# Kernel tuning notes

Hardware: AMD Instinct MI355X
Metric: run time of the kernel (lower is better)

The kernel has to match this reference:

```python
import math
import jax
import jax.numpy as jnp
from jax import lax

D_MODEL = 1024
BATCH = 16
SEQ = 2048
DEPTH = 4

CTX_LEN = 256
GRID_W = 64
HEAD_DIM = 64
NA_HEADS = D_MODEL // (2 * HEAD_DIM)
NA_KH = 8
NA_KW = 16
DIFF_HEADS = D_MODEL // (4 * HEAD_DIM)
DIFF_VDIM = 2 * HEAD_DIM
GQA_Q_HEADS = D_MODEL // HEAD_DIM
GQA_KV_HEADS = 4
GQA_GROUP = GQA_Q_HEADS // GQA_KV_HEADS
D_FF = 2816
CONV_WIDTH = 3
Q_BLOCK = 128
ROPE_BASE = 10000.0
EPS = 1e-6
N_EVEN = (DEPTH + 1) // 2
N_ODD = DEPTH // 2
ALPHA = (2 * DEPTH) ** 0.25
BETA = (8 * DEPTH) ** -0.25
NA_W = NA_HEADS * HEAD_DIM
DIFF_W = DIFF_HEADS * 2 * HEAD_DIM
GQA_QW = GQA_Q_HEADS * HEAD_DIM
GQA_KW = GQA_KV_HEADS * HEAD_DIM


def layer_norm(x, g, b):
    xf = x.astype(jnp.float32)
    mu = jnp.mean(xf, -1, keepdims=True)
    var = jnp.mean(jnp.square(xf - mu), -1, keepdims=True)
    return ((xf - mu) * lax.rsqrt(var + EPS)).astype(x.dtype) * g + b


def rms_norm(x, g):
    xf = x.astype(jnp.float32)
    return (xf * lax.rsqrt(jnp.mean(xf * xf, -1, keepdims=True) + EPS)).astype(x.dtype) * g


def softmax_f32(s):
    return jax.nn.softmax(s.astype(jnp.float32), axis=-1)


def modulate(x, shift, scale):
    return x * (1.0 + scale) + shift


def heads(t, n):
    b, t_len, _ = t.shape
    return t.reshape(b, t_len, n, -1).transpose(0, 2, 1, 3)


def merge_heads(t):
    b, n, t_len, d = t.shape
    return t.transpose(0, 2, 1, 3).reshape(b, t_len, n * d)


def rope_2d_tables(n_tokens, dtype):
    n_freq = HEAD_DIM // 4
    inv = ROPE_BASE ** (-jnp.arange(n_freq, dtype=jnp.float32) / n_freq)
    t = jnp.arange(n_tokens)
    row = (t // GRID_W).astype(jnp.float32)
    col = (t % GRID_W).astype(jnp.float32)
    ar = row[:, None] * inv
    ac = col[:, None] * inv
    ang = jnp.concatenate([ar, ar, ac, ac], -1)
    return jnp.cos(ang).astype(dtype), jnp.sin(ang).astype(dtype)


def apply_rope_2d(x, cos, sin):
    x1, x2, x3, x4 = jnp.split(x, 4, axis=-1)
    rot = jnp.concatenate([-x2, x1, -x4, x3], -1)
    return x * cos + rot * sin


def block_attention(q, k, v, scale):
    b, hk, g, s, d = q.shape
    nb = s // Q_BLOCK
    qb = jnp.moveaxis(q.reshape(b, hk, g, nb, Q_BLOCK, d), 3, 0)

    def one_block(qi):
        p = softmax_f32(jnp.einsum('bhgqd,bhkd->bhgqk', qi, k).astype(jnp.float32) * scale)
        return jnp.einsum('bhgqk,bhkd->bhgqd', p.astype(v.dtype), v)

    out = lax.map(one_block, qb)
    return jnp.moveaxis(out, 0, 3).reshape(b, hk, g, s, v.shape[-1])


def diff_block_attention(q1, q2, k1, k2, v, lam, scale):
    b, h, s, d = q1.shape
    nb = s // Q_BLOCK

    def to_blocks(t):
        return jnp.moveaxis(t.reshape(b, h, nb, Q_BLOCK, d), 2, 0)

    def one_block(qs):
        a1, a2 = qs
        p1 = softmax_f32(jnp.einsum('bhqd,bhkd->bhqk', a1, k1).astype(jnp.float32) * scale)
        p2 = softmax_f32(jnp.einsum('bhqd,bhkd->bhqk', a2, k2).astype(jnp.float32) * scale)
        return jnp.einsum('bhqk,bhkd->bhqd', (p1 - lam * p2).astype(v.dtype), v)

    out = lax.map(one_block, (to_blocks(q1), to_blocks(q2)))
    return jnp.moveaxis(out, 0, 2).reshape(b, h, s, v.shape[-1])


def neighbourhood_attention(q, k, v, kc, vc, rpb, scale):
    b, h, s, d = q.shape
    rows = s // GRID_W
    kh = min(NA_KH, rows)
    r = jnp.arange(rows)
    c = jnp.arange(GRID_W)
    row_start = jnp.clip(r - kh // 2, 0, rows - kh)
    col_start = jnp.clip(c - NA_KW // 2, 0, GRID_W - NA_KW)
    col_ok = (c[None, :] >= col_start[:, None]) & (c[None, :] < col_start[:, None] + NA_KW)
    dc_idx = jnp.clip(c[None, :] - c[:, None] + NA_KW - 1, 0, 2 * NA_KW - 2)
    bias_col = jnp.where(col_ok, rpb[:, :, dc_idx].astype(jnp.float32), -jnp.inf)
    k_grid = k.reshape(b, h, rows, GRID_W, d)
    v_grid = v.reshape(b, h, rows, GRID_W, d)
    q_rows = jnp.moveaxis(q.reshape(b, h, rows, GRID_W, d), 2, 0)
    n_loc = kh * GRID_W

    def one_row(args):
        qr, ri, rs = args
        kr = lax.dynamic_slice_in_dim(k_grid, rs, kh, axis=2)
        vr = lax.dynamic_slice_in_dim(v_grid, rs, kh, axis=2)
        bias = bias_col[:, rs + jnp.arange(kh) - ri + NA_KH - 1]
        s_loc = jnp.einsum('bhqd,bhikd->bhqik', qr, kr).astype(jnp.float32) * scale \
            + jnp.transpose(bias, (0, 2, 1, 3))[None]
        s_ctx = jnp.einsum('bhqd,bhld->bhql', qr, kc).astype(jnp.float32) * scale
        p = softmax_f32(jnp.concatenate([s_loc.reshape(b, h, GRID_W, n_loc), s_ctx], -1)).astype(v.dtype)
        return (jnp.einsum('bhqk,bhkd->bhqd', p[..., :n_loc], vr.reshape(b, h, n_loc, d))
                + jnp.einsum('bhql,bhld->bhqd', p[..., n_loc:], vc))

    out = lax.map(one_row, (q_rows, r, row_start))
    return jnp.moveaxis(out, 0, 2).reshape(b, h, s, d)


def mixer_ab(h, hc, w_in, w_o, rpb, lam_vec, subln_g, lambda_init, rope, need_ctx):
    cos, sin = rope
    scale = HEAD_DIM ** -0.5
    lv = lam_vec.astype(jnp.float32)
    lam = jnp.exp(jnp.sum(lv[0] * lv[1])) - jnp.exp(jnp.sum(lv[2] * lv[3])) + lambda_init
    splits = [NA_W, 2 * NA_W, 3 * NA_W, 3 * NA_W + DIFF_W, 3 * NA_W + 2 * DIFF_W]

    def project(t):
        nq, nk, nv, dq, dk, dv = jnp.split(t @ w_in, splits, axis=-1)
        return (heads(nq, NA_HEADS), heads(nk, NA_HEADS), heads(nv, NA_HEADS),
                heads(dq, 2 * DIFF_HEADS), heads(dk, 2 * DIFF_HEADS), heads(dv, DIFF_HEADS))

    def diff_post(o):
        return rms_norm(o, subln_g) * (1.0 - lambda_init)

    def out_proj(na_o, diff_o):
        return jnp.concatenate([merge_heads(na_o), merge_heads(diff_o)], -1) @ w_o

    nq, nk, nv, dq, dk, dv = project(h)
    cnq, cnk, cnv, cdq, cdk, cdv = project(hc)
    na = neighbourhood_attention(nq, nk, nv, cnk, cnv, rpb, scale)
    dq = apply_rope_2d(dq, cos, sin)
    dk = apply_rope_2d(dk, cos, sin)
    k1 = jnp.concatenate([dk[:, 0::2], cdk[:, 0::2]], axis=2)
    k2 = jnp.concatenate([dk[:, 1::2], cdk[:, 1::2]], axis=2)
    v_all = jnp.concatenate([dv, cdv], axis=2)
    diff = diff_post(diff_block_attention(dq[:, 0::2], dq[:, 1::2], k1, k2, v_all, lam, scale))
    y = out_proj(na, diff)
    if not need_ctx:
        return y, None
    na_c = block_attention(cnq[:, :, None], cnk, cnv, scale)[:, :, 0]
    diff_c = diff_post(diff_block_attention(cdq[:, 0::2], cdq[:, 1::2], cdk[:, 0::2], cdk[:, 1::2], cdv, lam, scale))
    return y, out_proj(na_c, diff_c)


def mixer_c(h, hc, w_in, w_o, qk_g, rope, need_ctx):
    cos, sin = rope
    scale = HEAD_DIM ** -0.5

    def project(t):
        b, t_len, _ = t.shape
        q, k, v = jnp.split(t @ w_in, [GQA_QW, GQA_QW + GQA_KW], axis=-1)
        q = rms_norm(heads(q, GQA_Q_HEADS), qk_g[0]).reshape(b, GQA_KV_HEADS, GQA_GROUP, t_len, HEAD_DIM)
        k = rms_norm(heads(k, GQA_KV_HEADS), qk_g[1])
        return q, k, heads(v, GQA_KV_HEADS)

    def out_proj(o):
        b, _, _, t_len, _ = o.shape
        return merge_heads(o.reshape(b, GQA_Q_HEADS, t_len, HEAD_DIM)) @ w_o

    q, k, v = project(h)
    cq, ck, cv = project(hc)
    q = apply_rope_2d(q, cos, sin)
    k = apply_rope_2d(k, cos, sin)
    y = out_proj(block_attention(q, jnp.concatenate([k, ck], 2), jnp.concatenate([v, cv], 2), scale))
    if not need_ctx:
        return y, None
    return y, out_proj(block_attention(cq, ck, cv, scale))


def conv_ffn(h, w_up, conv_w, conv_b, w_down):
    t_len = h.shape[1]
    pad = CONV_WIDTH // 2
    up = jnp.pad(h @ w_up, ((0, 0), (pad, pad), (0, 0)))
    u = sum(up[:, j:j + t_len] * conv_w[j] for j in range(CONV_WIDTH)) + conv_b
    a, g = jnp.split(u, 2, axis=-1)
    return (jax.nn.gelu(g) * a) @ w_down


def setup_inputs(seed: int = 0) -> dict:
    key = jax.random.key(seed)
    ks = jax.random.split(key, 32)
    f32 = jnp.float32
    D = D_MODEL

    def nrm(k, shape, s):
        return jax.random.normal(k, shape, f32) * s

    sd = D ** -0.5
    return {
        'x': nrm(ks[0], (BATCH, SEQ, D), 1.0),
        'c': nrm(ks[1], (BATCH, D), 1.0),
        'ctx': nrm(ks[2], (BATCH, CTX_LEN, D), 1.0),
        'c_ctx': nrm(ks[3], (D,), 1.0),
        'w_ada': nrm(ks[4], (DEPTH, D, 6 * D), sd),
        'b_ada': nrm(ks[5], (DEPTH, 6 * D), 0.02),
        'ln_g': 1.0 + nrm(ks[6], (DEPTH, 2, D), 0.02),
        'ln_b': nrm(ks[7], (DEPTH, 2, D), 0.02),
        'w_in_ab': jnp.concatenate([
            nrm(ks[8], (N_EVEN, D, 2 * NA_W), sd),
            nrm(ks[9], (N_EVEN, D, NA_W), BETA * sd),
            nrm(ks[10], (N_EVEN, D, 2 * DIFF_W), sd),
            nrm(ks[11], (N_EVEN, D, DIFF_HEADS * DIFF_VDIM), BETA * sd)], axis=-1),
        'w_o_ab': nrm(ks[12], (N_EVEN, NA_W + DIFF_HEADS * DIFF_VDIM, D), BETA * sd),
        'na_rpb': nrm(ks[13], (N_EVEN, NA_HEADS, 2 * NA_KH - 1, 2 * NA_KW - 1), 0.1),
        'diff_lambda': nrm(ks[14], (N_EVEN, 4, HEAD_DIM), 0.1),
        'diff_subln': 1.0 + nrm(ks[15], (N_EVEN, DIFF_VDIM), 0.02),
        'w_in_c': jnp.concatenate([
            nrm(ks[16], (N_ODD, D, GQA_QW + GQA_KW), sd),
            nrm(ks[17], (N_ODD, D, GQA_KW), BETA * sd)], axis=-1),
        'w_o_c': nrm(ks[18], (N_ODD, GQA_QW, D), BETA * GQA_QW ** -0.5),
        'gqa_qk_norm': 1.0 + nrm(ks[19], (N_ODD, 2, HEAD_DIM), 0.02),
        'w_up': nrm(ks[20], (DEPTH, D, 2 * D_FF), BETA * sd),
        'conv_w': nrm(ks[21], (DEPTH, CONV_WIDTH, 2 * D_FF), CONV_WIDTH ** -0.5),
        'conv_b': nrm(ks[22], (DEPTH, 2 * D_FF), 0.02),
        'w_down': nrm(ks[23], (DEPTH, D_FF, D), BETA * D_FF ** -0.5),
    }


def reference(x, c, ctx, c_ctx, w_ada, b_ada, ln_g, ln_b, w_in_ab, w_o_ab, na_rpb, diff_lambda,
              diff_subln, w_in_c, w_o_c, gqa_qk_norm, w_up, conv_w, conv_b, w_down):
    rope = rope_2d_tables(x.shape[1], x.dtype)
    cond = jax.nn.silu(c)
    cond_ctx = jax.nn.silu(c_ctx)
    xc = ctx
    for l in range(DEPTH):
        need_ctx = l < DEPTH - 1
        mod = jnp.split((cond @ w_ada[l] + b_ada[l])[:, None, :], 6, axis=-1)
        mod_c = jnp.split(cond_ctx @ w_ada[l] + b_ada[l], 6, axis=-1)
        h = modulate(x, mod[0], mod[1])
        hc = modulate(xc, mod_c[0], mod_c[1])
        if l % 2 == 0:
            i = l // 2
            lambda_init = 0.8 - 0.6 * math.exp(-0.3 * l)
            y, yc = mixer_ab(h, hc, w_in_ab[i], w_o_ab[i], na_rpb[i], diff_lambda[i], diff_subln[i],
                             lambda_init, rope, need_ctx)
        else:
            i = l // 2
            y, yc = mixer_c(h, hc, w_in_c[i], w_o_c[i], gqa_qk_norm[i], rope, need_ctx)
        x = layer_norm(ALPHA * x + mod[2] * y, ln_g[l, 0], ln_b[l, 0])
        f = conv_ffn(modulate(x, mod[3], mod[4]), w_up[l], conv_w[l], conv_b[l], w_down[l])
        x = layer_norm(ALPHA * x + mod[5] * f, ln_g[l, 1], ln_b[l, 1])
        if need_ctx:
# ... rest of the reference not shown
```

## Files before the change

### kernel.hip

```cpp
#include <hip/hip_runtime.h>
#include <hip/hip_cooperative_groups.h>
#include <cstdio>
namespace cg = cooperative_groups;

#ifndef PROBE
#define PROBE 0
#endif
#ifndef USE_XCD_BARRIER
#define USE_XCD_BARRIER 1
#endif
#ifndef MK_MULTI
#define MK_MULTI 0
#endif

#define DI __device__ __forceinline__
typedef unsigned short u16;
typedef __attribute__((ext_vector_type(8))) __bf16 bf8;
typedef __attribute__((ext_vector_type(2))) __bf16 bf2;
typedef __attribute__((ext_vector_type(2))) float f2;
typedef __attribute__((ext_vector_type(16))) float f32x16;
typedef __attribute__((ext_vector_type(4))) _Float16 h4;
typedef __attribute__((ext_vector_type(8))) _Float16 h8;
typedef __attribute__((ext_vector_type(4))) unsigned u32x4;
typedef __attribute__((ext_vector_type(2))) unsigned u32x2;
// ... 96 lines not shown
    const unsigned old = xb_add(&bar[XB_XSUB(b.x)], 1u);
    const unsigned gen = old / nloc;
    if (old + 1u == (gen + 1u) * nloc) {
      __builtin_amdgcn_fence(__ATOMIC_RELEASE, "agent");
      asm volatile("s_waitcnt vmcnt(0)" ::: "memory");
      const unsigned og = xb_add(&bar[XB_TOP], 1u);
      const unsigned tg = og / nx;
      if (og + 1u == (tg + 1u) * nx) xb_add(&bar[XB_TOPGEN], 1u);
      else XB_SPIN(xb_ld(&bar[XB_TOPGEN]) == tg, bar);
      __builtin_amdgcn_fence(__ATOMIC_ACQUIRE, "agent");
      xb_add(&bar[XB_XGEN(b.x)], 1u);
      asm volatile("s_waitcnt vmcnt(0)" ::: "memory");
    } else {
      XB_SPIN(xb_ld(&bar[XB_XGEN(b.x)]) == gen, bar);
      __builtin_amdgcn_fence(__ATOMIC_ACQUIRE, "agent");
      asm volatile("s_waitcnt vmcnt(0)" ::: "memory");
    }
  }
  __syncthreads();
}

DI void phase0_mods(const Params& p, char* smem) {
  float* condS = (float*)smem;
  float* red = (float*)(smem + 17 * 512 * 4);
  float* mods = (float*)(p.ws + OFF_MODS);
  const int t = tid(), lane = t & 63, w = __builtin_amdgcn_readfirstlane(t >> 6);
  const int cq = t & 15, kg = t >> 4;
  for (int item = bid(); item < 4 * 96; item += gridDim.x) {
    const int l = item / 96, cb = item % 96;
    const int col = cb * 64 + cq * 4;
    float acc[17][4];
#pragma unroll
    for (int i = 0; i < 17; ++i) { acc[i][0] = 0.f; acc[i][1] = 0.f; acc[i][2] = 0.f; acc[i][3] = 0.f; }
    for (int kh = 0; kh < 2; ++kh) {
      __syncthreads();
      for (int e = t; e < 17 * 512; e += NTHR) {
        const int i = e >> 9, k = (e & 511) + kh * 512;
        const float v = (i < 16) ? p.c[i * 1024 + k] : p.c_ctx[k];
        condS[e] = v / (1.f + __expf(-v));
      }
      __syncthreads();
      const float* wp = p.w_ada + ((size_t)l * 1024 + kh * 512 + kg * 16) * 6144 + col;
#pragma unroll 2
      for (int kk = 0; kk < 16; ++kk) {
        const f32x4n wv = *(const f32x4n*)(wp + (size_t)kk * 6144);
#pragma unroll
        for (int i = 0; i < 17; ++i) {
          const float cv = condS[i * 512 + kg * 16 + kk];
          acc[i][0] += cv * wv.x; acc[i][1] += cv * wv.y; acc[i][2] += cv * wv.z; acc[i][3] += cv * wv.w;
        }
      }
    }
#pragma unroll
    for (int i = 0; i < 17; ++i)
#pragma unroll
      for (int j = 0; j < 4; ++j) {
        float v = acc[i][j];
        v += shx(v, lane, 16);
        v += shx(v, lane, 32);
        acc[i][j] = v;
      }
    __syncthreads();
    if (lane < 16) {
#pragma unroll
      for (int i = 0; i < 17; ++i)
#pragma unroll
        for (int j = 0; j < 4; ++j) red[(w * 17 + i) * 64 + cq * 4 + j] = acc[i][j];
    }
    __syncthreads();
    for (int e = t; e < 17 * 64; e += NTHR) {
      const int i = e >> 6, cc = e & 63;
      float s = 0.f;
#pragma unroll
      for (int ww = 0; ww < NWAVE; ++ww) s += red[(ww * 17 + i) * 64 + cc];
      mods[(size_t)(l * 17 + i) * 6144 + cb * 64 + cc] = s + p.b_ada[l * 6144 + cb * 64 + cc];
    }
  }
}

DI void transpose_tile(const float* __restrict__ src, int ldsrc, int k0, int c0, int c1, u16* __restrict__ dst, int lddst, int p0, float* tileS) {
  const int t = tid();
  __syncthreads();
  {
    const int n = (t & 15) * 4;
    const int col = (n < 32) ? (c0 + n) : (c1 + n - 32);
#pragma unroll
    for (int j = 0; j < 2; ++j) {
      const int kk = (t >> 4) + 32 * j;
      const f32x4n v = *(const f32x4n*)(src + (size_t)(k0 + kk) * ldsrc + col);
      tileS[kk * 65 + n + 0] = v.x; tileS[kk * 65 + n + 1] = v.y; tileS[kk * 65 + n + 2] = v.z; tileS[kk * 65 + n + 3] = v.w;
    }
  }
  __syncthreads();
  {
    const int kk2 = (t & 7) * 8;
    const int n2 = t >> 3;
    u32x4 o;
    o.x = pack2(tileS[(kk2 + 0) * 65 + n2], tileS[(kk2 + 1) * 65 + n2]);
    o.y = pack2(tileS[(kk2 + 2) * 65 + n2], tileS[(kk2 + 3) * 65 + n2]);
    o.z = pack2(tileS[(kk2 + 4) * 65 + n2], tileS[(kk2 + 5) * 65 + n2]);
    o.w = pack2(tileS[(kk2 + 6) * 65 + n2], tileS[(kk2 + 7) * 65 + n2]);
    *(u32x4*)(dst + (size_t)(p0 + n2) * lddst + k0 + kk2) = o;
  }
}

DI void phase0_weights(const Params& p, char* smem) {
  float* tileS = (float*)smem;
  for (int item = bid(); item < 11776; item += gridDim.x) {
    int it = item;
    if (it < 1536) {
      const int i = it / 768, r = it % 768, kt = r / 48, nt = r % 48;
      transpose_tile(p.w_in_ab + (size_t)i * 1024 * 3072, 3072, kt * 64, nt * 64, nt * 64 + 32,
                     (u16*)(p.ws + OFF_WIN_E) + (size_t)i * 3072 * 1024, 1024, nt * 64, tileS);
      continue;
    }
    it -= 1536;
    if (it < 768) {
      const int i = it / 384, r = it % 384, kt = r / 24, nt = r % 24;
      transpose_tile(p.w_in_c + (size_t)i * 1024 * 1536, 1536, kt * 64, nt * 64, nt * 64 + 32,
                     (u16*)(p.ws + OFF_WIN_O) + (size_t)i * 1536 * 1024, 1024, nt * 64, tileS);
      continue;
    }
    it -= 768;
    if (it < 1024) {
      const int l = it / 256, r = it % 256, kt = r / 16, nt = r % 16;
      const float* src = ((l & 1) ? p.w_o_c : p.w_o_ab) + (size_t)(l >> 1) * 1024 * 1024;
      transpose_tile(src, 1024, kt * 64, nt * 64, nt * 64 + 32, (u16*)(p.ws + OFF_WO) + (size_t)l * 1024 * 1024, 1024, nt * 64, tileS);
      continue;
    }
    it -= 1024;
    if (it < 5632) {
      const int l = it / 1408, r = it % 1408, kt = r / 88, pt = r % 88;
      const int ntile = pt >> 2, wn = pt & 3;
      const int c0 = ntile * 128 + wn * 32;
      transpose_tile(p.w_up + (size_t)l * 1024 * 5632, 5632, kt * 64, c0, c0 + 2816,
                     (u16*)(p.ws + OFF_WUP) + (size_t)l * 5632 * 1024, 1024, pt * 64, tileS);
      continue;
    }
    it -= 5632;
    {
      const int l = it / 704, r = it % 704, kt = r / 16, nt = r % 16;
      transpose_tile(p.w_down + (size_t)l * 2816 * 1024, 1024, kt * 64, nt * 64, nt * 64 + 32,
                     (u16*)(p.ws + OFF_WD) + (size_t)l * 1024 * 2816, 2816, nt * 64, tileS);
    }
  }
}

DI void phase0_misc(const Params& p) {
  if (bid() != 0) return;
  const int t = tid();
  f32x2n* rope = (f32x2n*)(p.ws + OFF_ROPE);
  for (int e = t; e < 1024; e += NTHR) {
    const int pos = e >> 4, f = e & 15;
    const float inv = ex2(-(float)f * 0.8304820237218406f);
    const float ang = (float)pos * inv;
    rope[e] = f32x2n{__cosf(ang), __sinf(ang)};
  }
  if (t < 2) {
    const float* lv = p.diff_lambda + t * 256;
    float s1 = 0.f, s2 = 0.f;
    for (int k = 0; k < 64; ++k) { s1 += lv[k] * lv[64 + k]; s2 += lv[128 + k] * lv[192 + k]; }
    const float li = (t == 0) ? 0.2f : 0.47071301834358393f;
    ((float*)(p.ws + OFF_LAM))[t] = __expf(s1) - __expf(s2) + li;
  }
}

DI void phase_prep(const Params& p, int l, int which) {
  const int t = tid(), lane = t & 63, w = __builtin_amdgcn_readfirstlane(t >> 6);
  const int rows = (which == 1 && l == 3) ? NLAT : NROWS;
  const bool raw = (which == 0 && l == 0);
  const float* mods = (const float*)(p.ws + OFF_MODS);
  const float* g = raw ? nullptr : (which == 0 ? p.ln_g + ((l - 1) * 2 + 1) * 1024 : p.ln_g + (l * 2) * 1024);
  const float* bb = raw ? nullptr : (which == 0 ? p.ln_b + ((l - 1) * 2 + 1) * 1024 : p.ln_b + (l * 2) * 1024);
  _Float16* X = (_Float16*)(p.ws + OFF_X);
  u16* H = (u16*)(p.ws + OFF_H);
  constexpr int NR = 2;
  const int nwv = gridDim.x * NWAVE;
  for (int Rb = bid() * NWAVE + w; Rb < rows; Rb += nwv * NR) {
    float v[NR][16];
    int RR[NR];
#pragma unroll
    for (int u = 0; u < NR; ++u) {
      const int R0 = Rb + u * nwv;
      RR[u] = R0 < rows ? R0 : Rb;
    }
    if (raw) {
#pragma unroll
      for (int u = 0; u < NR; ++u) {
        const int R = RR[u];
        const float* src = (R < NLAT) ? p.x + (size_t)R * 1024 : p.ctx + (size_t)(R - NLAT) * 1024;
#pragma unroll
        for (int q = 0; q < 2; ++q) {
          const f32x4n a = *(const f32x4n*)(src + q * 512 + lane * 8);
          const f32x4n b = *(const f32x4n*)(src + q * 512 + lane * 8 + 4);
          v[u][q * 8 + 0] = a.x; v[u][q * 8 + 1] = a.y; v[u][q * 8 + 2] = a.z; v[u][q * 8 + 3] = a.w;
          v[u][q * 8 + 4] = b.x; v[u][q * 8 + 5] = b.y; v[u][q * 8 + 6] = b.z; v[u][q * 8 + 7] = b.w;
        }
      }
    } else {
#pragma unroll
      for (int u = 0; u < NR; ++u)
#pragma unroll
        for (int q = 0; q < 2; ++q) {
          const h8 a = *(const h8*)(X + (size_t)RR[u] * 1024 + q * 512 + lane * 8);
#pragma unroll
          for (int j = 0; j < 8; ++j) v[u][q * 8 + j] = (float)a[j];
        }
      float s[NR], mean[NR], s2[NR], rstd[NR];
#pragma unroll
      for (int u = 0; u < NR; ++u) {
        s[u] = 0.f;
#pragma unroll
        for (int j = 0; j < 16; ++j) s[u] += v[u][j];
      }
#pragma unroll
      for (int o = 1; o < 64; o <<= 1)
#pragma unroll
        for (int u = 0; u < NR; ++u) s[u] += shx(s[u], lane, o);
#pragma unroll
      for (int u = 0; u < NR; ++u) {
        mean[u] = s[u] * (1.f / 1024.f);
        s2[u] = 0.f;
#pragma unroll
        for (int j = 0; j < 16; ++j) { const float d = v[u][j] - mean[u]; s2[u] += d * d; }
// ... 308 lines not shown
      const int tu = lat ? (R & 2047) : 2048 + ((R - NLAT) & 255);
      float v[2][16];
#pragma unroll
      for (int nb = 0; nb < 2; ++nb)
#pragma unroll
        for (int i = 0; i < 16; ++i) v[nb][i] = acc[nb][mb][i];
      if (do_norm) {
        float ss = 0.f;
#pragma unroll
        for (int nb = 0; nb < 2; ++nb)
#pragma unroll
          for (int i = 0; i < 16; ++i) ss += v[nb][i] * v[nb][i];
        ss += shx(ss, (h * 32 + r), 32);
        const float rs = rsqrtf(ss * (1.f / 64.f) + EPS);
#pragma unroll
        for (int nb = 0; nb < 2; ++nb)
#pragma unroll
          for (int ig = 0; ig < 4; ++ig) {
            const f32x4n gv = *(const f32x4n*)(gn + nb * 32 + ig * 8 + h * 4);
            v[nb][ig * 4 + 0] *= rs * gv.x; v[nb][ig * 4 + 1] *= rs * gv.y;
            v[nb][ig * 4 + 2] *= rs * gv.z; v[nb][ig * 4 + 3] *= rs * gv.w;
          }
      }
      if (do_rope && lat) {
#pragma unroll
        for (int nb = 0; nb < 2; ++nb) {
          const int pos = (nb == 0) ? (tu >> 6) : (tu & 63);
#pragma unroll
          for (int i = 0; i < 8; ++i) {
            const f32x2n cs = rope[pos * 16 + crow(i, h)];
            const float x1 = v[nb][i], x2 = v[nb][i + 8];
            v[nb][i] = x1 * cs.x - x2 * cs.y;
            v[nb][i + 8] = x2 * cs.x + x1 * cs.y;
          }
        }
      }
      const int tokl = (mb & 1) * 32 + r;
      if (kind == 2) {
#pragma unroll
        for (int nb = 0; nb < 2; ++nb)
#pragma unroll
          for (int i = 0; i < 16; ++i) slab[(nb * 32 + crow(i, h)) * 72 + tokl] = f2bf(v[nb][i]);
      } else {
#pragma unroll
        for (int nb = 0; nb < 2; ++nb)
#pragma unroll
          for (int ig = 0; ig < 4; ++ig) {
            u32x2 o;
            o.x = pack2(v[nb][ig * 4 + 0], v[nb][ig * 4 + 1]);
            o.y = pack2(v[nb][ig * 4 + 2], v[nb][ig * 4 + 3]);
            *(u32x2*)(slab + tokl * 72 + nb * 32 + ig * 8 + h * 4) = o;
          }
      }
      if (mb & 1) {
        asm volatile("s_waitcnt lgkmcnt(0)" ::: "memory");
        const int lane = h * 32 + r;
        const int R0 = row0 + wm * 128 + (mb >> 1) * 64;
        const bool lat0 = R0 < NLAT;
        const int b0 = lat0 ? (R0 >> 11) : ((R0 - NLAT) >> 8);
        const int tu0 = lat0 ? (R0 & 2047) : 2048 + ((R0 - NLAT) & 255);
#pragma unroll
        for (int j = 0; j < 8; ++j) {
          const int rowl = (lane >> 3) + 8 * j, ch = lane & 7;
          const u32x4 val = *(const u32x4*)(slab + rowl * 72 + ch * 8);
          u16* dp;
          if (kind == 2) dp = VT + ((size_t)b0 * nvr + dst + rowl) * T + tu0 + ch * 8;
          else if (kind == 0) dp = QO + (size_t)(R0 + rowl) * 1024 + dst + ch * 8;
          else dp = Kb + (((size_t)b0 * nkh + dst) * T + tu0 + rowl) * 64 + ch * 8;
          *(u32x4*)dp = val;
        }
      }
    }
    __syncthreads();
  }
};

DI float gelu_tanh(float g) {
  const float u = g * g;
  const float t = g * (-2.302208198f - 0.1029432397f * u);
  const float e = ex2(t);
  return g * __builtin_amdgcn_rcpf(1.f + e);
}

DI f32x2n gelu_tanh2(f32x2n g, f32x2n c1, f32x2n c2, f32x2n one) {
  const f32x2n u = g * g;
  const f32x2n t = g * (u * c2 + c1);
  f32x2n e = {ex2(t.x), ex2(t.y)};
  e = e + one;
  const f32x2n rr = {__builtin_amdgcn_rcpf(e.x), __builtin_amdgcn_rcpf(e.y)};
  return g * rr;
}

struct EpiUp {
  u16* act; const float* cw; const float* cb; int row0, Mrows, nt; float* edge; u16* ostage;
  DI void operator()(f32x16 (&acc)[2][4], int wm, int wn, int r, int h) {
    float* eb = edge + ((wm * 4 + wn) * 2) * 64;
    if (r == 0) {
#pragma unroll
      for (int nb = 0; nb < 2; ++nb)
#pragma unroll
        for (int i = 0; i < 16; ++i) eb[nb * 32 + crow(i, h)] = acc[nb][0][i];
    }
    if (r == 31) {
#pragma unroll
      for (int nb = 0; nb < 2; ++nb)
#pragma unroll
        for (int i = 0; i < 16; ++i) eb[64 + nb * 32 + crow(i, h)] = acc[nb][3][i];
    }
    __syncthreads();
    const float* ob = edge + (((wm ^ 1) * 4 + wn) * 2) * 64 + (wm == 0 ? 0 : 64);
    const int sp = (h << 5) | ((r - 1) & 31), sn = (h << 5) | ((r + 1) & 31);
    const int Rb = row0 + wm * 128 + r;
    u16* ost = ostage + (wm * 4 + wn) * (128 * 40);
    float kc1 = -2.302208198f, kc2 = -0.1029432397f, kone = 1.f;
    asm volatile("" : "+v"(kc1), "+v"(kc2), "+v"(kone));
    const f32x2n gc1 = {kc1, kc1}, gc2 = {kc2, kc2}, gone = {kone, kone};
    int pmi[4], nmi[4];
#pragma unroll
    for (int mb = 0; mb < 4; ++mb) {
      const int R = Rb + mb * 32;
      const bool lat = R < NLAT;
      const int tt = lat ? (R & 2047) : ((R - NLAT) & 255);
      pmi[mb] = (tt == 0) ? 0 : -1;
      nmi[mb] = (tt == (lat ? 2047 : 255)) ? 0 : -1;
    }
#pragma unroll
    for (int ig = 0; ig < 4; ++ig)
#pragma unroll
      for (int qp = 0; qp < 2; ++qp) {
        const int i0 = ig * 4 + qp * 2;
        float u[2][4][2];
        int xp[2][4], SPC[2][4], SNC[2][4];
#pragma unroll
        for (int nb = 0; nb < 2; ++nb)
#pragma unroll
          for (int mb = 0; mb < 4; ++mb) xp[nb][mb] = (int)pack2(acc[nb][mb][i0], acc[nb][mb][i0 + 1]);
#pragma unroll
        for (int nb = 0; nb < 2; ++nb)
#pragma unroll
          for (int mb = 0; mb < 4; ++mb) {
            SPC[nb][mb] = __builtin_amdgcn_ds_bpermute(sp << 2, xp[nb][mb]);
            SNC[nb][mb] = __builtin_amdgcn_ds_bpermute(sn << 2, xp[nb][mb]);
          }
        __builtin_amdgcn_sched_barrier(0);
#pragma unroll
        for (int nb = 0; nb < 2; ++nb) {
          const int eop = (int)pack2(ob[nb * 32 + crow(i0, h)], ob[nb * 32 + crow(i0 + 1, h)]);
          float w0[2], w1[2], w2[2], bz[2];
          {
            const int ff = nt * 128 + wn * 32 + crow(i0, h) + nb * DFF;
            const f32x2n a0 = *(const f32x2n*)(cw + ff), a1 = *(const f32x2n*)(cw + 2 * DFF + ff), a2 = *(const f32x2n*)(cw + 4 * DFF + ff),
                         a3 = *(const f32x2n*)(cb + ff);
            w0[0] = a0.x; w0[1] = a0.y; w1[0] = a1.x; w1[1] = a1.y; w2[0] = a2.x; w2[1] = a2.y; bz[0] = a3.x; bz[1] = a3.y;
          }
#pragma unroll
          for (int mb = 0; mb < 4; ++mb) {
            int pv = (r == 0) ? (mb > 0 ? SPC[nb][mb > 0 ? mb - 1 : 0] : eop) : SPC[nb][mb];
            int nv = (r == 31) ? (mb < 3 ? SNC[nb][mb < 3 ? mb + 1 : 3] : eop) : SNC[nb][mb];
            pv &= pmi[mb];
            nv &= nmi[mb];
            const float prev0 = __int_as_float(pv << 16), prev1 = __int_as_float(pv & 0xffff0000);
            const float next0 = __int_as_float(nv << 16), next1 = __int_as_float(nv & 0xffff0000);
            u[nb][mb][0] = w0[0] * prev0 + w1[0] * acc[nb][mb][i0] + w2[0] * next0 + bz[0];
            u[nb][mb][1] = w0[1] * prev1 + w1[1] * acc[nb][mb][i0 + 1] + w2[1] * next1 + bz[1];
          }
        }
#pragma unroll
        for (int mb = 0; mb < 4; ++mb)
        {
          const f32x2n gg = {u[1][mb][0], u[1][mb][1]}, aa = {u[0][mb][0], u[0][mb][1]};
          const f32x2n o2 = gelu_tanh2(gg, gc1, gc2, gone) * aa;
          *(unsigned*)(ost + (mb * 32 + r) * 40 + ig * 8 + h * 4 + qp * 2) = pack2(o2.x, o2.y);
        }
      }
    asm volatile("s_waitcnt lgkmcnt(0)" ::: "memory");
    const int lane = h * 32 + r;
#pragma unroll
    for (int j = 0; j < 8; ++j) {
      const int tk = (lane >> 2) + 16 * j, ch = lane & 3;
      const int tr = wm * 128 + tk;
      const int R = row0 + tr;
      const u32x4 v = *(const u32x4*)(ost + tk * 40 + ch * 8);
      if ((tr >= 1) && (tr <= 254) && (R >= 0) && (R < Mrows))
        *(u32x4*)(act + (size_t)R * DFF + nt * 128 + wn * 32 + ch * 8) = v;
    }
    __syncthreads();
  }
};

DI bool tile_map(int id, int NT, int MT, int& mt, int& nt) {
  const int x = id & 7, q = id >> 3;
  nt = q % NT;
  mt = (q / NT) * 8 + x;
  return mt < MT;
}

DI void phase_qkv(const Params& p, int l, char* smem) {
  const int odd = l & 1;
  const int NT = odd ? 6 : 12;
  const u16* W = odd ? (const u16*)(p.ws + OFF_WIN_O) + (size_t)(l >> 1) * 1536 * 1024 : (const u16*)(p.ws + OFF_WIN_E) + (size_t)(l >> 1) * 3072 * 1024;
  const u16* H = (const u16*)(p.ws + OFF_H);
  for (int tile = bid(); tile < 144 * NT; tile += gridDim.x) {
    int mt, nt;
    if (!tile_map(tile, NT, 144, mt, nt)) continue;
    EpiQKV e;
    e.odd = odd; e.row0 = mt * 256; e.ntile = nt;
    e.QO = (u16*)(p.ws + OFF_QO); e.Kb = (u16*)(p.ws + OFF_K); e.VT = (u16*)(p.ws + OFF_VT);
    e.rope = (const f32x2n*)(p.ws + OFF_ROPE);
    e.qkn = p.gqa_qk_norm + (l >> 1) * 128;
    e.ostage = (u16*)smem;
    gemm_tile<4>(H, 1024, mt * 256, NROWS, W + (size_t)nt * 256 * 1024, 1024, 1024, smem, e, tile);
  }
}

struct EpiNull {
  float* sink;
  DI void operator()(f32x16 (&acc)[2][4], int wm, int wn, int r, int h) {
    float s = 0.f;
#pragma unroll
    for (int nb = 0; nb < 2; ++nb)
#pragma unroll
      for (int mb = 0; mb < 4; ++mb)
#pragma unroll
        for (int i = 0; i < 16; ++i) s += acc[nb][mb][i];
    if (s == 123.456f) *sink = s;
  }
};
DI void phase_qkv_null(const Params& p, int l, char* smem) {
  const int odd = l & 1;
  const int NT = odd ? 6 : 12;
  const u16* W = odd ? (const u16*)(p.ws + OFF_WIN_O) + (size_t)(l >> 1) * 1536 * 1024 : (const u16*)(p.ws + OFF_WIN_E) + (size_t)(l >> 1) * 3072 * 1024;
  const u16* H = (const u16*)(p.ws + OFF_H);
  for (int tile = bid(); tile < 144 * NT; tile += gridDim.x) {
    int mt, nt;
    if (!tile_map(tile, NT, 144, mt, nt)) continue;
    EpiNull e;
    e.sink = (float*)(p.ws + OFF_LAM + 64);
    gemm_tile<4>(H, 1024, mt * 256, NROWS, W + (size_t)nt * 256 * 1024, 1024, 1024, smem, e, tile);
  }
}

template <int MB>
DI void phase_res_t(const Params& p, int l, int which, char* smem) {
  constexpr int TR = 64 * MB;
  const int rows = (l == 3) ? NLAT : NROWS;
  const int MT = rows / TR;
  const u16* A = which ? (const u16*)(p.ws + OFF_ACT) : (const u16*)(p.ws + OFF_QO);
  const int lda = which ? DFF : 1024, K = which ? DFF : 1024;
  const u16* W = which ? (const u16*)(p.ws + OFF_WD) + (size_t)l * 1024 * DFF : (const u16*)(p.ws + OFF_WO) + (size_t)l * 1024 * 1024;
  const float* gate = (const float*)(p.ws + OFF_MODS) + (size_t)l * 17 * 6144 + (which ? 5 : 2) * 1024;
  for (int tile = bid(); tile < MT * 4; tile += gridDim.x) {
    int mt, nt;
    if (!tile_map(tile, 4, MT, mt, nt)) continue;
    EpiRes<MB> e;
    e.X = (_Float16*)(p.ws + OFF_X); e.gate = gate; e.row0 = mt * TR; e.n0 = nt * 256; e.ostage = (u16*)smem;
    gemm_tile<MB>(A, lda, mt * TR, rows, W + (size_t)nt * 256 * K, K, K, smem, e, tile);
  }
}
DI void phase_res(const Params& p, int l, int which, char* smem) {
  if (l == 3) phase_res_t<4>(p, l, which, smem);
  else phase_res_t<3>(p, l, which, smem);
}

DI void phase_up(const Params& p, int l, char* smem) {
  const int rows = (l == 3) ? NLAT : NROWS;
  const int MT = (rows + 253) / 254;
  const int MTP = (MT + 7) & ~7;
  const u16* W = (const u16*)(p.ws + OFF_WUP) + (size_t)l * 5632 * 1024;
  const u16* H = (const u16*)(p.ws + OFF_H);
  for (int tile = bid(); tile < MT * 22; tile += gridDim.x) {
    const int mt = tile / 22, nt = tile - mt * 22;
    EpiUp e;
    e.act = (u16*)(p.ws + OFF_ACT); e.cw = p.conv_w + (size_t)l * 3 * 5632; e.cb = p.conv_b + (size_t)l * 5632;
    e.row0 = mt * 254 - 1; e.Mrows = rows; e.nt = nt; e.edge = (float*)(smem + 131072); e.ostage = (u16*)smem;
    gemm_tile<4>(H, 1024, mt * 254 - 1, rows, W + (size_t)nt * 256 * 1024, 1024, 1024, smem, e, tile);
  }
}

struct AttnArgs {
  u16* qo;
  const u16 *k1, *k2, *vt;
  int s0, n0, n1;
  const float* rpb;
  int rq0, us;
  float lam, oml;
  const float* subln;
};

template <int DV, int MODE>
DI void attn_item(const AttnArgs& a, char* smem) {
  u16* Ks1 = (u16*)smem;
  u16* Ks2 = (u16*)(smem + 9216);
  u16* Vs = (u16*)(smem + 18432);
  float* rpbS = (float*)(smem + 36864);
  const int t = tid(), lane = t & 63, w = __builtin_amdgcn_readfirstlane(t >> 6), r = lane & 31, h = lane >> 5;
  constexpr int NDV = DV / 32;
  constexpr int NVL = DV / 64;
  const int nt = a.n0 + a.n1;

  const int qrow = (MODE == 1) ? ((w & 3) * 32 + r) : (w * 32 + r);
  const int qcoff = (MODE == 1) ? ((w >> 2) * 64) : 0;
  u16* qp = a.qo + (size_t)qrow * 1024;
  bf8 qf[4];
#pragma unroll
  for (int ks = 0; ks < 4; ++ks) qf[ks] = *(const bf8*)(qp + qcoff + ks * 16 + h * 8);
  const u16* Ks = (MODE == 1 && (w >> 2)) ? Ks2 : Ks1;

  int rq = 0, qc = 0, cs = 0, rsw = 0;
  if (MODE == 2) {
    __syncthreads();
    for (int e = t; e < 15 * 32; e += NTHR) {
      const int dr = e >> 5, dc = e & 31;
      rpbS[e] = (dc < 31) ? a.rpb[dr * 31 + dc] * LOG2E : 0.f;
    }
    rq = a.rq0 + (w >> 1);
    qc = (w & 1) * 32 + r;
    cs = qc - 8; cs = cs < 0 ? 0 : (cs > 48 ? 48 : cs);
    rsw = rq - 4; rsw = rsw < 0 ? 0 : (rsw > 24 ? 24 : rsw);
  }

  f32x16 O[NDV];
#pragma unroll
  for (int d = 0; d < NDV; ++d)
#pragma unroll
    for (int i = 0; i < 16; ++i) O[d][i] = 0.f;
  float m = -1e30f, lsum = 0.f;

  u32x4 rk1, rk2, rv[NVL];
  const int srow = t >> 3, sch = t & 7;
#define ATTN_FETCH(TT)                                                                                         \
  {                                                                                                            \
    const int tt_ = (TT);                                                                                      \
    const int key0_ = tt_ < a.n0 ? a.s0 + tt_ * 64 : 2048 + (tt_ - a.n0) * 64;                                 \
    rk1 = *(const u32x4*)(a.k1 + (size_t)(key0_ + srow) * 64 + sch * 8);                                       \
    if (MODE == 1) rk2 = *(const u32x4*)(a.k2 + (size_t)(key0_ + srow) * 64 + sch * 8);                        \
    _Pragma("unroll") for (int j = 0; j < NVL; ++j)                                                            \
        rv[j] = *(const u32x4*)(a.vt + (size_t)(srow + 64 * j) * T + key0_ + sch * 8);                         \
  }
  if (nt > 0) ATTN_FETCH(0)
  for (int tt = 0; tt < nt; ++tt) {
    __syncthreads();
    *(u32x4*)(Ks1 + srow * 72 + sch * 8) = rk1;
    if (MODE == 1) *(u32x4*)(Ks2 + srow * 72 + sch * 8) = rk2;
#pragma unroll
    for (int j = 0; j < NVL; ++j) *(u32x4*)(Vs + (srow + 64 * j) * 72 + sch * 8) = rv[j];
    __syncthreads();
    if (tt + 1 < nt) ATTN_FETCH(tt + 1)
    __builtin_amdgcn_sched_barrier(0);

    bool active = true;
    int kr = 0;
    const bool local = (MODE == 2) && (tt < a.n0);
    if (local) { kr = a.us + tt; active = (kr >= rsw) && (kr < rsw + 8); }
    if (active) {
// ... 267 lines not shown
  const u16* Kb = (const u16*)(p.ws + OFF_K);
  const u16* VT = (const u16*)(p.ws + OFF_VT);
  const bool need_ctx = l < 3;
  if (l & 1) {
    const int total = 1024 + (need_ctx ? 256 : 0);
    for (int id = bid(); id < total; id += gridDim.x) {
      AttnArgs a;
      a.k2 = nullptr; a.rpb = nullptr; a.rq0 = 0; a.us = 0; a.lam = 0.f; a.oml = 0.f; a.subln = nullptr;
      if (id < 1024) {
        const int x = id & 7, q = id >> 3, within = q & 15, g = (q >> 4) * 8 + x;
        const int b = g >> 2, kvh = g & 3, hq = kvh * 4 + (within >> 2), qb = within & 3;
        a.qo = QO + (size_t)(b * 2048 + qb * 512) * 1024 + hq * 64;
        a.k1 = Kb + ((size_t)b * 4 + kvh) * T * 64;
        a.vt = VT + ((size_t)b * 256 + kvh * 64) * T;
        a.s0 = 0; a.n0 = 32; a.n1 = 4;
        attn_item_q64(a, smem);
        continue;
      } else {
        const int id2 = id - 1024;
        const int hq = id2 & 15, b = id2 >> 4, kvh = hq >> 2;
        a.qo = QO + (size_t)(NLAT + b * 256) * 1024 + hq * 64;
        a.k1 = Kb + ((size_t)b * 4 + kvh) * T * 64;
        a.vt = VT + ((size_t)b * 256 + kvh * 64) * T;
        a.s0 = 0; a.n0 = 0; a.n1 = 4;
      }
      attn_item<64, 0>(a, smem);
    }
  } else {
    const int li = l >> 1;
    const float lam = ((const float*)(p.ws + OFF_LAM))[li];
    const float oml = 1.f - ((li == 0) ? 0.2f : 0.47071301834358393f);
    const int total = 1024 + 1024 + (need_ctx ? 128 + 128 : 0);
    for (int id = bid(); id < total; id += gridDim.x) {
      AttnArgs a;
      a.k2 = nullptr; a.rpb = nullptr; a.rq0 = 0; a.us = 0; a.lam = lam; a.oml = oml; a.subln = p.diff_subln + li * 128;
      if (id < 1024) {
        const int x = id & 7, q = id >> 3, qb = q & 15, g = (q >> 4) * 8 + x;
        const int b = g >> 2, j = g & 3;
        a.qo = QO + (size_t)(b * 2048 + qb * 128) * 1024 + 512 + j * 128;
        a.k1 = Kb + ((size_t)b * 16 + 8 + 2 * j) * T * 64;
        a.k2 = Kb + ((size_t)b * 16 + 8 + 2 * j + 1) * T * 64;
        a.vt = VT + ((size_t)b * 1024 + 512 + j * 128) * T;
        a.s0 = 0; a.n0 = 32; a.n1 = 4;
        attn_item<128, 1>(a, smem);
      } else if (id < 2048) {
        const int id2 = id - 1024;
        const int x = id2 & 7, q = id2 >> 3, pr = q & 7, g = (q >> 3) * 8 + x;
        const int b = g >> 3, hd = g & 7;
        const int r0 = 4 * pr;
        int rs0 = r0 - 4; rs0 = rs0 < 0 ? 0 : (rs0 > 24 ? 24 : rs0);
        int rs3 = r0 - 1; rs3 = rs3 < 0 ? 0 : (rs3 > 24 ? 24 : rs3);
        a.qo = QO + (size_t)(b * 2048 + r0 * 64) * 1024 + hd * 64;
        a.k1 = Kb + ((size_t)b * 16 + hd) * T * 64;
        a.vt = VT + ((size_t)b * 1024 + hd * 64) * T;
        a.s0 = rs0 * 64; a.n0 = rs3 + 8 - rs0; a.n1 = 4;
        a.rpb = p.na_rpb + ((size_t)li * 8 + hd) * 15 * 31;
        a.rq0 = r0; a.us = rs0;
        attn_item<64, 2>(a, smem);
      } else if (id < 2048 + 128) {
        const int g = id - 2048, b = g >> 3, hd = g & 7;
        a.qo = QO + (size_t)(NLAT + b * 256) * 1024 + hd * 64;
        a.k1 = Kb + ((size_t)b * 16 + hd) * T * 64;
        a.vt = VT + ((size_t)b * 1024 + hd * 64) * T;
        a.s0 = 0; a.n0 = 0; a.n1 = 4;
        attn_item<64, 0>(a, smem);
      } else {
        const int id2 = id - 2048 - 128;
        const int qb = id2 & 1, g = id2 >> 1, b = g >> 2, j = g & 3;
        a.qo = QO + (size_t)(NLAT + b * 256 + qb * 128) * 1024 + 512 + j * 128;
        a.k1 = Kb + ((size_t)b * 16 + 8 + 2 * j) * T * 64;
        a.k2 = Kb + ((size_t)b * 16 + 8 + 2 * j + 1) * T * 64;
        a.vt = VT + ((size_t)b * 1024 + 512 + j * 128) * T;
        a.s0 = 0; a.n0 = 0; a.n1 = 4;
        attn_item<128, 1>(a, smem);
      }
    }
  }
}

constexpr int N_PHASES = 30;
DI void run_phase(const Params& p, int ph, char* smem) {
  if (ph == 0) {
    phase0_mods(p, smem);
    phase0_weights(p, smem);
    phase0_misc(p);
    return;
  }
  if (ph == 29) { phase_final(p); return; }
  const int l = (ph - 1) / 7, s = (ph - 1) % 7;
  switch (s) {
    case 0: phase_prep(p, l, 0); break;
    case 1: phase_qkv(p, l, smem); break;
    case 2: phase_attn(p, l, smem); break;
    case 3: phase_res(p, l, 0, smem); break;
    case 4: phase_prep(p, l, 1); break;
    case 5: phase_up(p, l, smem); break;
    default: phase_res(p, l, 1, smem); break;
  }
}

#if MK_MULTI
__global__ void __launch_bounds__(512, 2) fwd_megakernel(Params p, int ph_lo, int ph_hi) {
  __shared__ __attribute__((aligned(16))) char smem[SMEM_BYTES];
  for (int ph = ph_lo; ph < ph_hi; ++ph) run_phase(p, ph, smem);
}
#else
#if USE_XCD_BARRIER
#define GRID_BARRIER() xcd_barrier(xb)
#else
#define GRID_BARRIER() grid.sync()
#endif
__global__ void __launch_bounds__(512, 2) fwd_megakernel(Params p, int ph_lo, int ph_hi) {
  __shared__ __attribute__((aligned(16))) char smem[SMEM_BYTES];
  __shared__ __attribute__((aligned(16))) unsigned xb_words[4];
  cg::grid_group grid = cg::this_grid();
  if (threadIdx.x < 4) xb_words[threadIdx.x] = 0u;
  __syncthreads();
  const XcdBarrier xb = xcd_barrier_post((unsigned*)(p.ws + OFF_BAR), (volatile LAS unsigned*)xb_words);
  phase0_mods(p, smem);
  phase0_weights(p, smem);
  phase0_misc(p);
  grid.sync();
#pragma unroll 1
  for (int l = 0; l < 4; ++l) {
    phase_prep(p, l, 0);
    GRID_BARRIER();
#if PROBE == 1
    phase_qkv(p, l, smem);
    GRID_BARRIER();
    phase_attn(p, l, smem);
    GRID_BARRIER();
#endif
#if PROBE == 2
    phase_qkv(p, l, smem);
    GRID_BARRIER();
#endif
#if PROBE == 4
    phase_qkv_null(p, l, smem);
    GRID_BARRIER();
#endif
#if PROBE == 5
    GRID_BARRIER(); GRID_BARRIER(); GRID_BARRIER(); GRID_BARRIER(); GRID_BARRIER(); GRID_BARRIER(); GRID_BARRIER();
#endif
    phase_qkv(p, l, smem);
    GRID_BARRIER();
    phase_attn(p, l, smem);
    GRID_BARRIER();
    phase_res(p, l, 0, smem);
    GRID_BARRIER();
    phase_prep(p, l, 1);
    GRID_BARRIER();
#if PROBE == 3
    phase_up(p, l, smem);
    GRID_BARRIER();
#endif
    phase_up(p, l, smem);
    GRID_BARRIER();
    phase_res(p, l, 1, smem);
    GRID_BARRIER();
  }
  phase_final(p);
}
#endif

extern "C" void kernel_launch(void* const* d_in, const int* in_sizes, int n_in, void* d_out, int out_size, void* d_ws, size_t ws_size,
                              hipStream_t stream) {
  static int grid_blocks = 0;
  if (!grid_blocks) {
    int dev = 0, cus = 0, per_cu = 0;
    hipGetDevice(&dev);
    hipDeviceGetAttribute(&cus, hipDeviceAttributeMultiprocessorCount, dev);
    hipOccupancyMaxActiveBlocksPerMultiprocessor(&per_cu, fwd_megakernel, NTHR, 0);
    per_cu = 1;
    grid_blocks = cus * per_cu;
  }
  if (ws_size < WS_NEEDED) fprintf(stderr, "workspace too small: %zu < %zu\n", ws_size, (size_t)WS_NEEDED);
  Params p{};
  p.x = (const float*)d_in[0]; p.c = (const float*)d_in[1]; p.ctx = (const float*)d_in[2]; p.c_ctx = (const float*)d_in[3];
  p.w_ada = (const float*)d_in[4]; p.b_ada = (const float*)d_in[5]; p.ln_g = (const float*)d_in[6]; p.ln_b = (const float*)d_in[7];
  p.w_in_ab = (const float*)d_in[8]; p.w_o_ab = (const float*)d_in[9]; p.na_rpb = (const float*)d_in[10];
  p.diff_lambda = (const float*)d_in[11]; p.diff_subln = (const float*)d_in[12]; p.w_in_c = (const float*)d_in[13];
  p.w_o_c = (const float*)d_in[14]; p.gqa_qk_norm = (const float*)d_in[15]; p.w_up = (const float*)d_in[16];
  p.conv_w = (const float*)d_in[17]; p.conv_b = (const float*)d_in[18]; p.w_down = (const float*)d_in[19];
  p.out = (float*)d_out;
  p.ws = (char*)d_ws;
  hipMemsetAsync((char*)d_ws + OFF_BAR, 0, 16384, stream);
#if MK_MULTI
  for (int ph = 0; ph < N_PHASES; ++ph) {
    hipLaunchKernelGGL(fwd_megakernel, dim3(grid_blocks), dim3(NTHR), 0, stream, p, ph, ph + 1);
  }
#else
  int lo = 0, hi = N_PHASES;
  void* args[] = {&p, &lo, &hi};
  hipError_t e = hipLaunchCooperativeKernel((void*)fwd_megakernel, dim3(grid_blocks), dim3(NTHR), args, 0, stream);
  if (e != hipSuccess) fprintf(stderr, "cooperative launch failed: %s (grid %d)\n", hipGetErrorString(e), grid_blocks);
#endif
}
```

Measured before the change: 7.248 ms.

## Defer later-layer weight transposes into layer-0 attention phase and simplify epilogues

Weight conversion for layers after the first is taken out of the startup phase and run during layer 0's attention phase. Odd blocks convert before their attention work and even blocks after it, so the conversion overlaps attention instead of stalling the whole grid before layer 0. The transpose loader now uses scalar loads instead of float4 loads. The up-projection epilogue replaces the batched bpermute and packed f32x2 GELU with per-row bpermutes, float masks and scalar GELU. The up tile loop also uses tile_map with padded tiles. Scalar loads and the reworked epilogue may cost bandwidth or instructions, and the deferred conversion may unbalance the attention phase.

```diff
diff --git a/kernel.hip b/kernel.hip
--- a/kernel.hip
+++ b/kernel.hip
@@ -202,13 +202,12 @@
   const int t = tid();
   __syncthreads();
   {
-    const int n = (t & 15) * 4;
+    const int n = t & 63;
     const int col = (n < 32) ? (c0 + n) : (c1 + n - 32);
 #pragma unroll
-    for (int j = 0; j < 2; ++j) {
-      const int kk = (t >> 4) + 32 * j;
-      const f32x4n v = *(const f32x4n*)(src + (size_t)(k0 + kk) * ldsrc + col);
-      tileS[kk * 65 + n + 0] = v.x; tileS[kk * 65 + n + 1] = v.y; tileS[kk * 65 + n + 2] = v.z; tileS[kk * 65 + n + 3] = v.w;
+    for (int j = 0; j < 8; ++j) {
+      const int kk = (t >> 6) + 8 * j;
+      tileS[kk * 65 + n] = src[(size_t)(k0 + kk) * ldsrc + col];
     }
   }
   __syncthreads();
@@ -224,12 +223,13 @@
   }
 }
 
-DI void phase0_weights(const Params& p, char* smem) {
+DI void phase0_weights(const Params& p, char* smem, int sel) {
   float* tileS = (float*)smem;
   for (int item = bid(); item < 11776; item += gridDim.x) {
     int it = item;
     if (it < 1536) {
       const int i = it / 768, r = it % 768, kt = r / 48, nt = r % 48;
+      if ((i == 0) != (sel == 0)) continue;
       transpose_tile(p.w_in_ab + (size_t)i * 1024 * 3072, 3072, kt * 64, nt * 64, nt * 64 + 32,
                      (u16*)(p.ws + OFF_WIN_E) + (size_t)i * 3072 * 1024, 1024, nt * 64, tileS);
       continue;
@@ -237,6 +237,7 @@
     it -= 1536;
     if (it < 768) {
       const int i = it / 384, r = it % 384, kt = r / 24, nt = r % 24;
+      if (sel == 0) continue;
       transpose_tile(p.w_in_c + (size_t)i * 1024 * 1536, 1536, kt * 64, nt * 64, nt * 64 + 32,
                      (u16*)(p.ws + OFF_WIN_O) + (size_t)i * 1536 * 1024, 1024, nt * 64, tileS);
       continue;
@@ -244,6 +245,7 @@
     it -= 768;
     if (it < 1024) {
       const int l = it / 256, r = it % 256, kt = r / 16, nt = r % 16;
+      if ((l == 0) != (sel == 0)) continue;
       const float* src = ((l & 1) ? p.w_o_c : p.w_o_ab) + (size_t)(l >> 1) * 1024 * 1024;
       transpose_tile(src, 1024, kt * 64, nt * 64, nt * 64 + 32, (u16*)(p.ws + OFF_WO) + (size_t)l * 1024 * 1024, 1024, nt * 64, tileS);
       continue;
@@ -251,6 +253,7 @@
     it -= 1024;
     if (it < 5632) {
       const int l = it / 1408, r = it % 1408, kt = r / 88, pt = r % 88;
+      if ((l == 0) != (sel == 0)) continue;
       const int ntile = pt >> 2, wn = pt & 3;
       const int c0 = ntile * 128 + wn * 32;
       transpose_tile(p.w_up + (size_t)l * 1024 * 5632, 5632, kt * 64, c0, c0 + 2816,
@@ -260,6 +263,7 @@
     it -= 5632;
     {
       const int l = it / 704, r = it % 704, kt = r / 16, nt = r % 16;
+      if ((l == 0) != (sel == 0)) continue;
       transpose_tile(p.w_down + (size_t)l * 2816 * 1024, 1024, kt * 64, nt * 64, nt * 64 + 32,
                      (u16*)(p.ws + OFF_WD) + (size_t)l * 1024 * 2816, 2816, nt * 64, tileS);
     }
@@ -734,15 +738,6 @@
   return g * __builtin_amdgcn_rcpf(1.f + e);
 }
 
-DI f32x2n gelu_tanh2(f32x2n g, f32x2n c1, f32x2n c2, f32x2n one) {
-  const f32x2n u = g * g;
-  const f32x2n t = g * (u * c2 + c1);
-  f32x2n e = {ex2(t.x), ex2(t.y)};
-  e = e + one;
-  const f32x2n rr = {__builtin_amdgcn_rcpf(e.x), __builtin_amdgcn_rcpf(e.y)};
-  return g * rr;
-}
-
 struct EpiUp {
   u16* act; const float* cw; const float* cb; int row0, Mrows, nt; float* edge; u16* ostage;
   DI void operator()(f32x16 (&acc)[2][4], int wm, int wn, int r, int h) {
@@ -764,17 +759,14 @@
     const int sp = (h << 5) | ((r - 1) & 31), sn = (h << 5) | ((r + 1) & 31);
     const int Rb = row0 + wm * 128 + r;
     u16* ost = ostage + (wm * 4 + wn) * (128 * 40);
-    float kc1 = -2.302208198f, kc2 = -0.1029432397f, kone = 1.f;
-    asm volatile("" : "+v"(kc1), "+v"(kc2), "+v"(kone));
-    const f32x2n gc1 = {kc1, kc1}, gc2 = {kc2, kc2}, gone = {kone, kone};
-    int pmi[4], nmi[4];
+    float pm[4], nm[4];
 #pragma unroll
     for (int mb = 0; mb < 4; ++mb) {
       const int R = Rb + mb * 32;
       const bool lat = R < NLAT;
       const int tt = lat ? (R & 2047) : ((R - NLAT) & 255);
-      pmi[mb] = (tt == 0) ? 0 : -1;
-      nmi[mb] = (tt == (lat ? 2047 : 255)) ? 0 : -1;
+      pm[mb] = (tt == 0) ? 0.f : 1.f;
+      nm[mb] = (tt == (lat ? 2047 : 255)) ? 0.f : 1.f;
     }
 #pragma unroll
     for (int ig = 0; ig < 4; ++ig)
@@ -782,22 +774,12 @@
       for (int qp = 0; qp < 2; ++qp) {
         const int i0 = ig * 4 + qp * 2;
         float u[2][4][2];
-        int xp[2][4], SPC[2][4], SNC[2][4];
-#pragma unroll
-        for (int nb = 0; nb < 2; ++nb)
-#pragma unroll
-          for (int mb = 0; mb < 4; ++mb) xp[nb][mb] = (int)pack2(acc[nb][mb][i0], acc[nb][mb][i0 + 1]);
-#pragma unroll
-        for (int nb = 0; nb < 2; ++nb)
-#pragma unroll
-          for (int mb = 0; mb < 4; ++mb) {
-            SPC[nb][mb] = __builtin_amdgcn_ds_bpermute(sp << 2, xp[nb][mb]);
-            SNC[nb][mb] = __builtin_amdgcn_ds_bpermute(sn << 2, xp[nb][mb]);
-          }
-        __builtin_amdgcn_sched_barrier(0);
 #pragma unroll
         for (int nb = 0; nb < 2; ++nb) {
-          const int eop = (int)pack2(ob[nb * 32 + crow(i0, h)], ob[nb * 32 + crow(i0 + 1, h)]);
+          int xp[4];
+#pragma unroll
+          for (int mb = 0; mb < 4; ++mb) xp[mb] = (int)pack2(acc[nb][mb][i0], acc[nb][mb][i0 + 1]);
+          const float eo0 = ob[nb * 32 + crow(i0, h)], eo1 = ob[nb * 32 + crow(i0 + 1, h)];
           float w0[2], w1[2], w2[2], bz[2];
           {
             const int ff = nt * 128 + wn * 32 + crow(i0, h) + nb * DFF;
@@ -805,25 +787,29 @@
                          a3 = *(const f32x2n*)(cb + ff);
             w0[0] = a0.x; w0[1] = a0.y; w1[0] = a1.x; w1[1] = a1.y; w2[0] = a2.x; w2[1] = a2.y; bz[0] = a3.x; bz[1] = a3.y;
           }
+          int spm = 0;
 #pragma unroll
           for (int mb = 0; mb < 4; ++mb) {
-            int pv = (r == 0) ? (mb > 0 ? SPC[nb][mb > 0 ? mb - 1 : 0] : eop) : SPC[nb][mb];
-            int nv = (r == 31) ? (mb < 3 ? SNC[nb][mb < 3 ? mb + 1 : 3] : eop) : SNC[nb][mb];
-            pv &= pmi[mb];
-            nv &= nmi[mb];
-            const float prev0 = __int_as_float(pv << 16), prev1 = __int_as_float(pv & 0xffff0000);
-            const float next0 = __int_as_float(nv << 16), next1 = __int_as_float(nv & 0xffff0000);
+            const int spc = __builtin_amdgcn_ds_bpermute(sp << 2, xp[mb]);
+            const int snc = __builtin_amdgcn_ds_bpermute(sn << 2, xp[mb]);
+            const int snn = (mb < 3) ? __builtin_amdgcn_ds_bpermute(sn << 2, xp[mb < 3 ? mb + 1 : 3]) : 0;
+            const int pv = (mb > 0) ? ((r == 0) ? spm : spc) : spc;
+            const int nv = (mb < 3) ? ((r == 31) ? snn : snc) : snc;
+            float prev0 = __int_as_float(pv << 16), prev1 = __int_as_float(pv & 0xffff0000);
+            float next0 = __int_as_float(nv << 16), next1 = __int_as_float(nv & 0xffff0000);
+            if (mb == 0 && r == 0) { prev0 = eo0; prev1 = eo1; }
+            if (mb == 3 && r == 31) { next0 = eo0; next1 = eo1; }
+            spm = spc;
+            prev0 *= pm[mb]; prev1 *= pm[mb];
+            next0 *= nm[mb]; next1 *= nm[mb];
             u[nb][mb][0] = w0[0] * prev0 + w1[0] * acc[nb][mb][i0] + w2[0] * next0 + bz[0];
             u[nb][mb][1] = w0[1] * prev1 + w1[1] * acc[nb][mb][i0 + 1] + w2[1] * next1 + bz[1];
           }
         }
 #pragma unroll
         for (int mb = 0; mb < 4; ++mb)
-        {
-          const f32x2n gg = {u[1][mb][0], u[1][mb][1]}, aa = {u[0][mb][0], u[0][mb][1]};
-          const f32x2n o2 = gelu_tanh2(gg, gc1, gc2, gone) * aa;
-          *(unsigned*)(ost + (mb * 32 + r) * 40 + ig * 8 + h * 4 + qp * 2) = pack2(o2.x, o2.y);
-        }
+          *(unsigned*)(ost + (mb * 32 + r) * 40 + ig * 8 + h * 4 + qp * 2) =
+              pack2(gelu_tanh(u[1][mb][0]) * u[0][mb][0], gelu_tanh(u[1][mb][1]) * u[0][mb][1]);
       }
     asm volatile("s_waitcnt lgkmcnt(0)" ::: "memory");
     const int lane = h * 32 + r;
@@ -920,8 +906,9 @@
   const int MTP = (MT + 7) & ~7;
   const u16* W = (const u16*)(p.ws + OFF_WUP) + (size_t)l * 5632 * 1024;
   const u16* H = (const u16*)(p.ws + OFF_H);
-  for (int tile = bid(); tile < MT * 22; tile += gridDim.x) {
-    const int mt = tile / 22, nt = tile - mt * 22;
+  for (int tile = bid(); tile < MTP * 22; tile += gridDim.x) {
+    int mt, nt;
+    if (!tile_map(tile, 22, MT, mt, nt)) continue;
     EpiUp e;
     e.act = (u16*)(p.ws + OFF_ACT); e.cw = p.conv_w + (size_t)l * 3 * 5632; e.cb = p.conv_b + (size_t)l * 5632;
     e.row0 = mt * 254 - 1; e.Mrows = rows; e.nt = nt; e.edge = (float*)(smem + 131072); e.ostage = (u16*)smem;
@@ -1355,7 +1342,7 @@
 DI void run_phase(const Params& p, int ph, char* smem) {
   if (ph == 0) {
     phase0_mods(p, smem);
-    phase0_weights(p, smem);
+    phase0_weights(p, smem, 0);
     phase0_misc(p);
     return;
   }
@@ -1391,7 +1378,7 @@
   __syncthreads();
   const XcdBarrier xb = xcd_barrier_post((unsigned*)(p.ws + OFF_BAR), (volatile LAS unsigned*)xb_words);
   phase0_mods(p, smem);
-  phase0_weights(p, smem);
+  phase0_weights(p, smem, 0);
   phase0_misc(p);
   grid.sync();
 #pragma unroll 1
@@ -1417,7 +1404,9 @@
 #endif
     phase_qkv(p, l, smem);
     GRID_BARRIER();
+    if (l == 0 && (bid() & 1)) phase0_weights(p, smem, 1);
     phase_attn(p, l, smem);
+    if (l == 0 && !(bid() & 1)) phase0_weights(p, smem, 1);
     GRID_BARRIER();
     phase_res(p, l, 0, smem);
     GRID_BARRIER();
```

Result: no change. 7.202 ms (-0.6%).
